# Optimization experiments

Measured on AMD Instinct MI355X. Metric: run time of the kernel, lower is better.

The kernel has to match this reference:

```python
import jax, jax.numpy as jnp
from jax import lax
import numpy as np

D_MODEL = 1024
BATCH = 8
SEQ = 4096
DEPTH = 2
DEC_BATCH = 2
DEC_SEQ = 8192

GRID_W = 64
HEAD_DIM = 64
RW_HEADS = D_MODEL // 256
AT_HEADS = D_MODEL // 128
AT_KV_HEADS = AT_HEADS // 4
AT_GROUP = AT_HEADS // AT_KV_HEADS
ML_HEADS = D_MODEL // 256
RW_W = RW_HEADS * HEAD_DIM
AT_W = AT_HEADS * HEAD_DIM
AT_KV_W = AT_KV_HEADS * HEAD_DIM
ML_W = ML_HEADS * HEAD_DIM
MIX_W = RW_W + AT_W + ML_W
DECAY_LORA = 64
AAA_LORA = 64
GATE_LORA = 128
D_FF = 4 * D_MODEL
Q_BLOCK = 128
ML_CHUNK = 64
ROPE_THETA = 10000.0
NORM_EPS = 1e-6
RW_LN_EPS = 64e-5
RW_COLS = 3 * RW_W + 2 * DECAY_LORA + 2 * AAA_LORA + GATE_LORA
AT_COLS = AT_W + 2 * AT_KV_W
ML_COLS = 4 * ML_W + 4 * ML_HEADS
N_IN = RW_COLS + AT_COLS + ML_COLS


def split_cols(t, sizes):
    idx = np.cumsum(sizes)[:-1].tolist()
    return jnp.split(t, idx, axis=-1)


def rmsnorm(x, g):
    xf = x.astype(jnp.float32)
    y = xf * lax.rsqrt(jnp.mean(xf * xf, axis=-1, keepdims=True) + NORM_EPS)
    return (y * g.astype(jnp.float32)).astype(x.dtype)


def neighbours(y):
    prev = jnp.pad(y[:, :-1], ((0, 0), (1, 0), (0, 0)))
    nxt = jnp.pad(y[:, 1:], ((0, 0), (0, 1), (0, 0)))
    return prev, nxt


def flip_t(t):
    return jnp.flip(t, axis=1)


def rwkv_scan(r, w, k, v, kk, a):
    B, S, H, N = r.shape
    xs = tuple(jnp.moveaxis(t, 1, 0) for t in (r, w, k, v, kk, a))

    def step(st, inp):
        rt, wt, kt, vt, kkt, at = inp
        sa = jnp.einsum('bhij,bhj->bhi', st, -kkt)
        st = st * wt[:, :, None, :] + sa[..., None] * (kkt * at)[:, :, None, :] + vt[..., None] * kt[:, :, None, :]
        yt = jnp.einsum('bhij,bhj->bhi', st, rt)
        return st, yt

    s0 = jnp.zeros((B, H, N, N), jnp.float32)
    _, ys = lax.scan(step, s0, xs)
    return jnp.moveaxis(ys, 0, 1)


def rwkv_mixer(cols, w0, w2, a0, a2, g2, k_k, k_a, r_k, ln_w, ln_b):
    B, S, _ = cols.shape
    r, k, v, wd, ad, gd = split_cols(cols, [RW_W, RW_W, RW_W, 2 * DECAY_LORA, 2 * AAA_LORA, GATE_LORA])
    heads = lambda t: t.reshape(B, S, RW_HEADS, HEAD_DIM)
    kk = heads(k * k_k)
    kk = kk / jnp.maximum(jnp.sqrt(jnp.sum(kk * kk, axis=-1, keepdims=True)), 1e-12)
    g = jax.nn.sigmoid(gd) @ g2
    rh, vh = heads(r), heads(v)
    wkv = 0.0
    bonus = 0.0
    for d in range(2):
        wl = jnp.tanh(wd[..., d * DECAY_LORA:(d + 1) * DECAY_LORA]) @ w2[d]
        decay = jnp.exp(-jnp.exp(-jax.nn.softplus(-(w0[d] + wl)) - 0.5))
        a = jax.nn.sigmoid(a0[d] + ad[..., d * AAA_LORA:(d + 1) * AAA_LORA] @ a2[d])
        kd = heads(k * (1.0 + (a - 1.0) * k_a))
        seq_in = (rh, heads(decay), kd, vh, kk, heads(a))
        if d == 0:
            y_d = rwkv_scan(*seq_in)
        else:
            y_d = flip_t(rwkv_scan(*[flip_t(t) for t in seq_in]))
        wkv = wkv + y_d
        bonus = bonus + jnp.sum(rh * kd * r_k, axis=-1, keepdims=True) * vh
    mu = jnp.mean(wkv, axis=-1, keepdims=True)
    var = jnp.mean(jnp.square(wkv - mu), axis=-1, keepdims=True)
    y = ((wkv - mu) * lax.rsqrt(var + RW_LN_EPS)).reshape(B, S, RW_W) * ln_w + ln_b
    return (y + bonus.reshape(B, S, RW_W)) * g


def rope_tables(seq_len):
    rows = seq_len // GRID_W
    row_idx, col_idx = jnp.meshgrid(jnp.arange(rows), jnp.arange(GRID_W), indexing='ij')
    row = row_idx.reshape(-1).astype(jnp.float32)
    col = col_idx.reshape(-1).astype(jnp.float32)
    n_freq = HEAD_DIM // 4
    inv = ROPE_THETA ** (-jnp.arange(n_freq, dtype=jnp.float32) / n_freq)
    ang_r = row[:, None] * inv
    ang_c = col[:, None] * inv
    ang = jnp.concatenate([ang_r, ang_r, ang_c, ang_c], axis=-1)
    return jnp.cos(ang), jnp.sin(ang)


def rotate_halves(x):
    n_freq = HEAD_DIM // 4
    xs = x.reshape(x.shape[:-1] + (2, 2, n_freq))
    rot = jnp.stack([-xs[..., 1, :], xs[..., 0, :]], axis=-2)
    return rot.reshape(x.shape)


def attention_mixer(cols, q_norm, k_norm, cos, sin):
    B, S, _ = cols.shape
    q, k, v = split_cols(cols, [AT_W, AT_KV_W, AT_KV_W])
    q = rmsnorm(q.reshape(B, S, AT_KV_HEADS, AT_GROUP, HEAD_DIM), q_norm)
    k = rmsnorm(k.reshape(B, S, AT_KV_HEADS, HEAD_DIM), k_norm)
    v = v.reshape(B, S, AT_KV_HEADS, HEAD_DIM)
    q = q * cos[None, :, None, None, :] + rotate_halves(q) * sin[None, :, None, None, :]
    k = k * cos[None, :, None, :] + rotate_halves(k) * sin[None, :, None, :]
    q = q * (HEAD_DIM ** -0.5)
    nq = S // Q_BLOCK
    qb = q.reshape(B, nq, Q_BLOCK, AT_KV_HEADS, AT_GROUP, HEAD_DIM).transpose(1, 0, 2, 3, 4, 5)

    def one_block(q_blk):
        s = jnp.einsum('bqhgd,bkhd->bhgqk', q_blk, k)
        p = jax.nn.softmax(s.astype(jnp.float32), axis=-1)
        return jnp.einsum('bhgqk,bkhd->bqhgd', p, v)

    o = lax.map(one_block, qb)
    return o.transpose(1, 0, 2, 3, 4, 5).reshape(B, S, AT_W)


def mlstm_chunked(q, k, v, ig, lf):
    B, S, H, Dh = q.shape
    L = ML_CHUNK
    nc = S // L
    to_c = lambda t: t.reshape(B, nc, L, H, Dh).transpose(0, 3, 1, 2, 4)
    to_g = lambda t: t.reshape(B, nc, L, H).transpose(0, 3, 1, 2)
    q, k, v = to_c(q), to_c(k), to_c(v)
    ig, lf = to_g(ig), to_g(lf)
    b = jnp.cumsum(lf, axis=-1)
    bL = b[..., -1]
    g = bL[..., None] - b + ig
    mg = jnp.max(g, axis=-1)
    wgt = jnp.exp(g - mg[..., None])
    Kc = jnp.einsum('bhcl,bhcld,bhcle->bhcde', wgt, v, k)
    Nc = jnp.einsum('bhcl,bhcle->bhce', wgt, k)

    def step(carry, inp):
        C, n, m = carry
        bl, mgc, kc, ncc = inp
        m_new = jnp.maximum(bl + m, mgc)
        a1 = jnp.exp(bl + m - m_new)
        a2 = jnp.exp(mgc - m_new)
        C_new = a1[..., None, None] * C + a2[..., None, None] * kc
        n_new = a1[..., None] * n + a2[..., None] * ncc
        return (C_new, n_new, m_new), (C, n, m)

    xs = (jnp.moveaxis(bL, 2, 0), jnp.moveaxis(mg, 2, 0), jnp.moveaxis(Kc, 2, 0), jnp.moveaxis(Nc, 2, 0))
    init = (jnp.zeros((B, H, Dh, Dh), jnp.float32), jnp.zeros((B, H, Dh), jnp.float32), jnp.zeros((B, H), jnp.float32))
    _, (Cp, Np, Mp) = lax.scan(step, init, xs)
    Cp = jnp.moveaxis(Cp, 0, 2)
    Np = jnp.moveaxis(Np, 0, 2)
    Mp = jnp.moveaxis(Mp, 0, 2)
    lower = jnp.tril(jnp.ones((L, L), dtype=bool))
    Dm = jnp.where(lower, b[..., :, None] - b[..., None, :] + ig[..., None, :], -jnp.inf)
    inter = b + Mp[..., None]
    m_t = jnp.maximum(jnp.max(Dm, axis=-1), inter)
    P = jnp.exp(Dm - m_t[..., None]) * jnp.einsum('bhctd,bhcsd->bhcts', q, k)
    sc = jnp.exp(inter - m_t)
    num = jnp.einsum('bhcts,bhcsd->bhctd', P, v) + sc[..., None] * jnp.einsum('bhcde,bhcte->bhctd', Cp, q)
    den = jnp.sum(P, axis=-1) + sc * jnp.einsum('bhce,bhcte->bhct', Np, q)
    h = num / jnp.maximum(jnp.abs(den), jnp.exp(-m_t))[..., None]
    return h.transpose(0, 2, 3, 1, 4).reshape(B, S, H, Dh)


def mlstm_mixer(cols, conv_w, i_bias, f_bias, norm_w):
    B, S, _ = cols.shape
    qk, v, o, ig, fg = split_cols(cols, [2 * ML_W, ML_W, ML_W, 2 * ML_HEADS, 2 * ML_HEADS])
    prev, nxt = neighbours(qk)
    qk = jax.nn.silu(conv_w[0] * prev + conv_w[1] * qk + conv_w[2] * nxt)
    q, k = split_cols(qk, [ML_W, ML_W])
    heads = lambda t: t.reshape(B, S, ML_HEADS, HEAD_DIM)
    q, k, v = heads(q), heads(k) * (HEAD_DIM ** -0.5), heads(v)
    h = 0.0
    for d in range(2):
        ig_d = ig[..., d * ML_HEADS:(d + 1) * ML_HEADS] + i_bias[d]
        lf_d = jax.nn.log_sigmoid(fg[..., d * ML_HEADS:(d + 1) * ML_HEADS] + f_bias[d])
        if d == 0:
            h = h + mlstm_chunked(q, k, v, ig_d, lf_d)
        else:
            h = h + flip_t(mlstm_chunked(flip_t(q), flip_t(k), flip_t(v), flip_t(ig_d), flip_t(lf_d)))
    h = rmsnorm(h, norm_w.reshape(ML_HEADS, HEAD_DIM)).reshape(B, S, ML_W)
    return jax.nn.sigmoid(o) * h


def trunk(x, P):
    S = x.shape[1]
    cos, sin = rope_tables(S)
    for l in range(DEPTH):
        xin = rmsnorm(x, P['norm1_g'][l])
        proj = (xin @ P['w_in'][l]).astype(jnp.float32)
        rw, at, ml = split_cols(proj, [RW_COLS, AT_COLS, ML_COLS])
        prev, nxt = neighbours(rw)
        rw = rw + (0.5 * (prev + nxt) - rw) * P['rw_mu'][l]
        y_rw = rwkv_mixer(rw, P['rw_w0'][l], P['rw_w2'][l], P['rw_a0'][l], P['rw_a2'][l], P['rw_g2'][l],
                          P['rw_kk'][l], P['rw_ka'][l], P['rw_rk'][l], P['rw_lnw'][l], P['rw_lnb'][l])
        y_at = attention_mixer(at, P['at_qn'][l], P['at_kn'][l], cos, sin)
        y_ml = mlstm_mixer(ml, P['ml_conv'][l], P['ml_ib'][l], P['ml_fb'][l], P['ml_nw'][l])
        mix = jnp.concatenate([y_rw, y_at, y_ml], axis=-1).astype(x.dtype)
        h = x + mix @ P['w_out'][l]
        hn = rmsnorm(h, P['norm2_g'][l])
        x = h + jnp.square(jax.nn.relu(hn @ P['mlp_w1'][l])) @ P['mlp_w2'][l]
    return rmsnorm(x, P['final_g'])


def setup_inputs(seed: int = 0) -> dict:
    key = jax.random.key(seed)
    ks = jax.random.split(key, 32)
    f32 = jnp.float32
    nrm = lambda k, shape, s: jax.random.normal(k, shape, f32) * s
    gain = lambda k, shape: 1.0 + 0.02 * jax.random.normal(k, shape, f32)
    f_bias = jnp.broadcast_to(jnp.linspace(3.0, 6.0, ML_HEADS, dtype=f32), (DEPTH, 2, ML_HEADS))
    return {
        "x_prompt": jax.random.normal(ks[0], (BATCH, SEQ, D_MODEL), f32),
        "x_sample": jax.random.normal(ks[1], (DEC_BATCH, DEC_SEQ, D_MODEL), f32),
        "norm1_g": gain(ks[2], (DEPTH, D_MODEL)),
        "w_in": nrm(ks[3], (DEPTH, D_MODEL, N_IN), D_MODEL ** -0.5),
        "rw_mu": jax.random.uniform(ks[4], (DEPTH, RW_COLS), f32),
        "rw_w0": nrm(ks[5], (DEPTH, 2, RW_W), 1.0) + 0.5,
        "rw_w2": nrm(ks[6], (DEPTH, 2, DECAY_LORA, RW_W), 0.3 * DECAY_LORA ** -0.5),
        "rw_a0": nrm(ks[7], (DEPTH, 2, RW_W), 0.1),
        "rw_a2": nrm(ks[8], (DEPTH, 2, AAA_LORA, RW_W), 0.3 * AAA_LORA ** -0.5),
# ... rest of the reference not shown
```

## Files before the change

### kernel.hip

```cpp
#include <hip/hip_runtime.h>
#include <hip/hip_cooperative_groups.h>
#include <cstdio>
#include <cstdint>
namespace cg = cooperative_groups;
namespace pg8 {
#define PG8_LAS __attribute__((address_space(3)))
typedef unsigned short bf16_t;
typedef short bf16x8 __attribute__((ext_vector_type(8)));
typedef float f32x4 __attribute__((ext_vector_type(4)));
typedef unsigned u32x4 __attribute__((ext_vector_type(4)));
constexpr int BM = 256, BK = 64, HALF = 128, HTB = HALF * BK * 2  , STAGE_BYTES = 8 * HTB, NXCD = 8, WGM = 8;

__host__ __device__ __forceinline__ int lds_byte(int r, int c) { const int st = (r >> 4) * 2 + (c >> 5), rr = r & 15, cc = c & 31, ob = rr * 64 + cc * 2; return st * 1024 + (ob ^ (((ob >> 9) & 1) << 5)); }
__host__ __device__ __forceinline__ void stage_rc(int b, int& R, int& C) { const int st = b / 1024, sb = b % 1024, swz = sb ^ (((sb >> 9) & 1) << 5); R = (st >> 1) * 16 + swz / 64; C = (st & 1) * 32 + (swz % 64) / 2; }
__host__ __device__ __forceinline__ int perm32(int rho) { const int n = rho >> 4, i = rho & 15; return 8 * (i >> 2) + 4 * n + (i & 3); }

struct Unit { int pm, pn; };
struct Gemm { const bf16_t* A; const bf16_t* Bt; int M, N, K; };

struct StaticOrder {
    int nM, nN, nwg, G, c;
    __host__ __device__ void init(int M, int N, int G_, int c_) { nM = M / BM; nN = N / BM; nwg = nM * nN; G = G_; c = c_; }
    __host__ __device__ bool next(int i, Unit& u) const {
        const long L = (long)i * G + c; if (L >= nwg) return false;
// ... 200 lines not shown
        sum = 0u; cnt = 0u; mine = 0u;
#pragma unroll
        for (unsigned j = 0; j < 16; ++j) { const unsigned c = xb_ld(&bar[XB_XCNT(j)]); sum += c; cnt += (c > 0u) ? 1u : 0u; mine = (j == x) ? c : mine; }
        if (sum == G) break;
        __builtin_amdgcn_s_sleep(1);
        if ((++sp & 255u) == 0u) { if (xb_ld(&bar[XB_TMO])) break; if (sp > XB_SPIN_CAP) { atomicAdd(&bar[XB_TMO], 1u); break; } }
    }
    nloc = mine > 0u ? mine : 1u; nx = cnt > 0u ? cnt : 1u;
}

__device__ __forceinline__ void xcd_barrier(const XcdBarrier& b) {
    asm volatile("s_waitcnt vmcnt(0)" ::: "memory");
    __syncthreads();
    if (threadIdx.x == 0) {
        unsigned* bar = b.bar;
        __builtin_amdgcn_s_waitcnt(0);
        unsigned nloc = b.st[0], nx = b.st[1];
        if (nloc == 0u) { xcd_barrier_complete(bar, b.x, nloc, nx); b.st[0] = nloc; b.st[1] = nx; }
        const unsigned old = xb_add(&bar[XB_XSUB(b.x)], 1u);
        const unsigned gen = old / nloc;
        if (old + 1u == (gen + 1u) * nloc) {
            __builtin_amdgcn_fence(__ATOMIC_RELEASE, "agent");
            asm volatile("s_waitcnt vmcnt(0)" ::: "memory");
            const unsigned og = xb_add(&bar[XB_TOP], 1u);
            const unsigned tg = og / nx;
            if (og + 1u == (tg + 1u) * nx) xb_add(&bar[XB_TOPGEN], 1u);
            else XB_SPIN(xb_ld(&bar[XB_TOPGEN]) == tg, bar);
            __builtin_amdgcn_fence(__ATOMIC_ACQUIRE, "agent");
            xb_add(&bar[XB_XGEN(b.x)], 1u);
            asm volatile("s_waitcnt vmcnt(0)" ::: "memory");
        } else {
            XB_SPIN(xb_ld(&bar[XB_XGEN(b.x)]) == gen, bar);
            __builtin_amdgcn_fence(__ATOMIC_ACQUIRE, "agent");
            asm volatile("s_waitcnt vmcnt(0)" ::: "memory");
        }
    }
    __syncthreads();
}

struct EpiProj {
    static constexpr bool PERM = true, AFTER_DRAIN = false;
    bf16_t* O; const float* ss;
    DI void operator()(const pg8::f32x4 (&acc)[2][2][4][2], const pg8::Unit& u, int wr, int wc, int fr, int fq) const {
        const int row0 = u.pm * 256 + wr * 64 + fr, col0 = u.pn * 256 + wc * 32 + 8 * fq;
#pragma unroll
        for (int ai = 0; ai < 2; ++ai)
#pragma unroll
            for (int m = 0; m < 4; ++m) {
                const int row = row0 + ai * 128 + m * 16;
                const float rs = rsqrtf(ss[row] * (1.f / 1024.f) + 1e-6f);
                bf16_t* rp = O + (size_t)row * NPROJ + col0;
#pragma unroll
                for (int bj = 0; bj < 2; ++bj) {
                    pg8::f32x4 v0 = acc[ai][bj][m][0] * rs, v1 = acc[ai][bj][m][1] * rs;
                    u32x4 w; w.x = cvtpk(v0[0], v0[1]); w.y = cvtpk(v0[2], v0[3]); w.z = cvtpk(v1[0], v1[1]); w.w = cvtpk(v1[2], v1[3]);
                    *(u32x4*)(rp + bj * 128) = w;
                }
            }
    }
};
struct EpiRelu2 {
    static constexpr bool PERM = true, AFTER_DRAIN = false;
    bf16_t* O; const float* ss;
    DI void operator()(const pg8::f32x4 (&acc)[2][2][4][2], const pg8::Unit& u, int wr, int wc, int fr, int fq) const {
        const int row0 = u.pm * 256 + wr * 64 + fr, col0 = u.pn * 256 + wc * 32 + 8 * fq;
#pragma unroll
        for (int ai = 0; ai < 2; ++ai)
#pragma unroll
            for (int m = 0; m < 4; ++m) {
                const int row = row0 + ai * 128 + m * 16;
                const float rs = rsqrtf(ss[row] * (1.f / 1024.f) + 1e-6f);
                bf16_t* rp = O + (size_t)row * HFF + col0;
#pragma unroll
                for (int bj = 0; bj < 2; ++bj) {
                    pg8::f32x4 v0 = acc[ai][bj][m][0] * rs, v1 = acc[ai][bj][m][1] * rs;
#pragma unroll
                    for (int j = 0; j < 4; ++j) { float a = fmaxf(v0[j], 0.f); v0[j] = a * a; float b = fmaxf(v1[j], 0.f); v1[j] = b * b; }
                    u32x4 w; w.x = cvtpk(v0[0], v0[1]); w.y = cvtpk(v0[2], v0[3]); w.z = cvtpk(v1[0], v1[1]); w.w = cvtpk(v1[2], v1[3]);
                    *(u32x4*)(rp + bj * 128) = w;
                }
            }
    }
};
template <bool WRITE_HB, bool DO_SS, bool FIRST = false> struct EpiRes {
    static constexpr bool PERM = true, AFTER_DRAIN = false;
    float* X; bf16_t* HB; float* ss; const float* xin0; const float* xin1;
    DI void operator()(const pg8::f32x4 (&acc)[2][2][4][2], const pg8::Unit& u, int wr, int wc, int fr, int fq) const {
        const int row0 = u.pm * 256 + wr * 64 + fr, col0 = u.pn * 256 + wc * 32 + 8 * fq;
#pragma unroll
        for (int ai = 0; ai < 2; ++ai)
#pragma unroll
            for (int m = 0; m < 4; ++m) {
                const int row = row0 + ai * 128 + m * 16;
                float* xp = X + (size_t)row * DM + col0;
                const float* rp = FIRST ? ((row < 32768 ? xin0 + (size_t)row * DM : xin1 + (size_t)(row - 32768) * DM) + col0) : xp;
                float sq = 0.f;
#pragma unroll
                for (int bj = 0; bj < 2; ++bj) {
                    pg8::f32x4 a0 = *(const pg8::f32x4*)(rp + bj * 128), a1 = *(const pg8::f32x4*)(rp + bj * 128 + 4);
                    a0 += acc[ai][bj][m][0]; a1 += acc[ai][bj][m][1];
                    *(pg8::f32x4*)(xp + bj * 128) = a0; *(pg8::f32x4*)(xp + bj * 128 + 4) = a1;
                    if (WRITE_HB) { u32x4 w; w.x = cvtpk(a0[0], a0[1]); w.y = cvtpk(a0[2], a0[3]); w.z = cvtpk(a1[0], a1[1]); w.w = cvtpk(a1[2], a1[3]);
                        *(u32x4*)(HB + (size_t)row * DM + col0 + bj * 128) = w; }
                    if (DO_SS) sq += a0[0] * a0[0] + a0[1] * a0[1] + a0[2] * a0[2] + a0[3] * a0[3] + a1[0] * a1[0] + a1[1] * a1[1] + a1[2] * a1[2] + a1[3] * a1[3];
                }
                if (DO_SS) { sq += __shfl_xor(sq, 16); sq += __shfl_xor(sq, 32); if (fq == 0) atomicAdd(ss + row, sq); }
            }
    }
};

DI void transpose_tile(const float* src, int N, int nvalid, const float* gain, bf16_t* dst, int K, int kt, int nt, LAS float* tile, int tid) {
    const int a = tid & 63, b8 = tid >> 6;
#pragma unroll
    for (int i = 0; i < 8; ++i) { const int k = b8 + 8 * i, n = nt * 64 + a; float v = (n < nvalid) ? src[(size_t)(kt * 64 + k) * N + n] : 0.f; if (gain) v *= gain[kt * 64 + k]; tile[k * 65 + a] = v; }
    __syncthreads();
#pragma unroll
    for (int i = 0; i < 8; ++i) { const int n = b8 + 8 * i; dst[(size_t)(nt * 64 + n) * K + kt * 64 + a] = f2bf(tile[a * 65 + n]); }
    __syncthreads();
}
DI void convert_tile(const KP& p, int it, LAS float* tile, int tid) {
    {
        const int l = it / 3072; int r = it % 3072;
        const float* src; const float* gain; bf16_t* dst; int N, nvalid, K, kt, nt;
        if (r < 768) { src = p.in[3] + (size_t)l * 1024 * NIN; N = NIN; nvalid = NIN; K = 1024; gain = p.in[2] + l * 1024; dst = (bf16_t*)(p.ws + WS_WIN) + (size_t)l * NPROJ * 1024; kt = r / 48; nt = r % 48; }
        else if (r < 1024) { r -= 768; src = p.in[21] + (size_t)l * 1024 * 1024; N = 1024; nvalid = 1024; K = 1024; gain = nullptr; dst = (bf16_t*)(p.ws + WS_WOUT) + (size_t)l * 1024 * 1024; kt = r / 16; nt = r % 16; }
        else if (r < 2048) { r -= 1024; src = p.in[23] + (size_t)l * 1024 * 4096; N = 4096; nvalid = 4096; K = 1024; gain = p.in[22] + l * 1024; dst = (bf16_t*)(p.ws + WS_W1) + (size_t)l * 4096 * 1024; kt = r / 64; nt = r % 64; }
        else { r -= 2048; const int h = r / 512; r %= 512; src = p.in[24] + (size_t)l * 4096 * 1024 + (size_t)h * 2048 * 1024; N = 1024; nvalid = 1024; K = 2048; gain = nullptr;
               dst = (bf16_t*)(p.ws + WS_W2) + (size_t)l * 2 * 1024 * 2048 + (size_t)h * 1024 * 2048; kt = r / 16; nt = r % 16; }
        transpose_tile(src, N, nvalid, gain, dst, K, kt, nt, tile, tid);
    }
}
DI void p0_phase(const KP& p, LAS unsigned char* lds, int tid, int G, int bid) {
    LAS float* tile = (LAS float*)lds;
    for (int it = bid; it < 768; it += G) convert_tile(p, it, tile, tid);
    const int wave = tid >> 6, lane = tid & 63;
    float* ss = (float*)(p.ws + WS_SS);
    bf16_t* xb = (bf16_t*)(p.ws + WS_X1);
    for (int row = bid * 8 + wave; row < T; row += G * 8) {
        const float* xs = (row < 32768) ? p.in[0] + (size_t)row * DM : p.in[1] + (size_t)(row - 32768) * DM;
        float sq = 0.f;
#pragma unroll
        for (int j = 0; j < 4; ++j) {
            const int c = (j * 64 + lane) * 4;
            const f32x4 v = *(const f32x4*)(xs + c);
            u32x2 w; w.x = cvtpk(v[0], v[1]); w.y = cvtpk(v[2], v[3]);
            *(u32x2*)(xb + (size_t)row * DM + c) = w;
            sq += v[0] * v[0] + v[1] * v[1] + v[2] * v[2] + v[3] * v[3];
        }
#pragma unroll
        for (int o = 32; o >= 1; o >>= 1) sq += __shfl_xor(sq, o);
        if (lane == 0) ss[row] = sq;
    }
    for (int i = bid * NTHR + tid; i < 4 * T; i += G * NTHR) ss[T + i] = 0.f;
    if (bid == 0) {
        if (tid < 64) ((unsigned*)(p.ws + WS_CNT))[tid] = 0u;
        float2* tab = (float2*)(p.ws + WS_TAB);
        for (int idx = tid; idx < 2048; idx += NTHR) { const int pos = idx >> 4, f = idx & 15; const float inv = powf(10000.f, -(float)f / 16.f); const float ang = (float)pos * inv; tab[idx] = make_float2(cosf(ang), sinf(ang)); }
    }
}

DI void prep_phase(const KP& p, int l, LAS unsigned char* lds, int tid, int G, int bid) {
    bf16_t* proj = (bf16_t*)(p.ws + WS_R);
    bf16_t* vT = (bf16_t*)(p.ws + WS_VT);
    const float2* tab = (const float2*)(p.ws + WS_TAB);
    const float* qn = p.in[15] + l * 64; const float* kn = p.in[16] + l * 64;
    const int wave = tid >> 6, lane = tid & 63, g = lane >> 4, li = lane & 15;
    LAS bf16_t* vts = (LAS bf16_t*)lds;
    for (int unit = bid; unit < T / 64; unit += G) {
        const int tok0 = unit * 64;
        for (int i = 0; i < 8; ++i) {
            const int tok = tok0 + wave * 8 + i; int len; const int st = tok_seq_start(tok, len); const int pos = tok - st; const int prow = pos >> 6, pcol = pos & 63;
#pragma unroll
            for (int it = 0; it < 3; ++it) {
                const bool act = (it < 2) || (g < 2);
                const int colbase = (it < 2) ? C_AQ + (it * 4 + g) * 64 : C_AK + (g & 1) * 64;
                const float* wn = (it < 2) ? qn : kn;
                bf16_t* ptr = proj + (size_t)tok * NPROJ + colbase + li * 4;
                const u32x2 raw = *(const u32x2*)ptr;
                float x[4] = {bflo(raw.x), bfhi(raw.x), bflo(raw.y), bfhi(raw.y)};
                float sq = x[0] * x[0] + x[1] * x[1] + x[2] * x[2] + x[3] * x[3];
                sq = red16(sq);
                const float rinv = rsqrtf(sq * (1.f / 64.f) + 1e-6f);
                const f32x4 w4 = *(const f32x4*)(wn + li * 4);
                const int idx = (li >> 3) ? pcol : prow; const bool second = (li >> 2) & 1;
                const float scale = (it < 2) ? 0.125f * 1.4426950408889634f : 1.f;
                float o[4];
#pragma unroll
                for (int j = 0; j < 4; ++j) {
                    const float y = x[j] * rinv * w4[j];
                    const float pr = __shfl_xor(y, 4);
                    const int f = (li * 4 + j) & 15;
                    const float2 cs = tab[idx * 16 + f];
                    o[j] = (second ? (y * cs.x + pr * cs.y) : (y * cs.x - pr * cs.y)) * scale;
                }
                if (act) { u32x2 w; w.x = cvtpk(o[0], o[1]); w.y = cvtpk(o[2], o[3]); *(u32x2*)ptr = w; }
            }
        }
#pragma unroll
        for (int i = 0; i < 2; ++i) { const int idx = tid + NTHR * i; const int tl = idx >> 4, c8 = (idx & 15) * 8;
            const u32x4 v = *(const u32x4*)(proj + (size_t)(tok0 + tl) * NPROJ + C_AV + c8); *(LAS u32x4*)(vts + tl * 136 + c8) = v; }
        __syncthreads();
        { const int c = tid >> 2, tq = tid & 3; unsigned w[8];
#pragma unroll
          for (int j = 0; j < 8; ++j) { const unsigned lo = vts[(tq * 16 + 2 * j) * 136 + c], hi = vts[(tq * 16 + 2 * j + 1) * 136 + c]; w[j] = lo | (hi << 16); }
          u32x4 a = {w[0], w[1], w[2], w[3]}, b = {w[4], w[5], w[6], w[7]};
          bf16_t* dp = vT + (size_t)c * T + tok0 + tq * 16; *(u32x4*)dp = a; *(u32x4*)(dp + 8) = b; }
        __syncthreads();
    }
}

DI void attn_unit(const KP& p, int l, int unit, LAS unsigned char* lds, int tid) {
    const float* qnw = p.in[15] + l * 64; const float* knw = p.in[16] + l * 64;
    const bf16_t* proj = (const bf16_t*)(p.ws + WS_R);
    const bf16_t* vT = (const bf16_t*)(p.ws + WS_VT);
    bf16_t* mix = (bf16_t*)(p.ws + WS_X1);
    int seq, kvh, qt;
    if (unit < 512) { seq = 8 + (unit >> 8); const int r = unit & 255; kvh = r >> 7; qt = r & 127; }
    else { const int u2 = unit - 512; seq = u2 >> 7; const int r = u2 & 127; kvh = r >> 6; qt = r & 63; }
    int start, len; seq_info(seq, start, len);
    const int nk = len >> 6;
    const int wave = tid >> 6, lane = tid & 63, r32 = lane & 31, hh = lane >> 5;
    const int head = kvh * 4 + (wave >> 1);
    const int q0 = start + qt * 64 + (wave & 1) * 32;
    bf16x8 qf[4];
    { const bf16_t* qp = proj + (size_t)(q0 + r32) * NPROJ + C_AQ + head * 64 + hh * 8;
#pragma unroll
      for (int ks = 0; ks < 4; ++ks) qf[ks] = *(const bf16x8*)(qp + ks * 16); }
    f32x16 o0 = zero16(), o1 = zero16();
    float lsum = 0.f;
    f32x16 sinit;
    { float mq = fabsf(qnw[lane]), mk = fabsf(knw[lane]);
#pragma unroll
      for (int o = 32; o >= 1; o >>= 1) { mq = fmaxf(mq, __shfl_xor(mq, o)); mk = fmaxf(mk, __shfl_xor(mk, o)); }
      const float bnd = 64.f * 0.125f * 1.4426950408889634f * 1.01f * mq * mk;
#pragma unroll
      for (int i = 0; i < 16; ++i) sinit[i] = -bnd; }
    const int lrow = tid >> 3, lseg = tid & 7;
    const bf16_t* kptr = proj + (size_t)(start + lrow) * NPROJ + C_AK + kvh * 64 + lseg * 8;
    const bf16_t* vptr = vT + (size_t)(kvh * 64 + lrow) * T + start + lseg * 8;
    const int lds_off = lrow * 144 + lseg * 16;
    u32x4 kreg = *(const u32x4*)kptr, vreg = *(const u32x4*)vptr;
    *(LAS u32x4*)(lds + lds_off) = kreg; *(LAS u32x4*)(lds + 9216 + lds_off) = vreg;
    __syncthreads();
    for (int j = 0; j < nk; ++j) {
        const bool more = (j + 1 < nk);
        if (more) { kreg = *(const u32x4*)(kptr + (size_t)(j + 1) * 64 * NPROJ); vreg = *(const u32x4*)(vptr + (j + 1) * 64); }
        LAS unsigned char* Ks = lds + (j & 1) * 18432; LAS unsigned char* Vs = Ks + 9216;
        f32x16 s0 = sinit, s1 = sinit;
#pragma unroll
        for (int ks = 0; ks < 4; ++ks) {
            const bf16x8 a0 = *(const LAS bf16x8*)(Ks + r32 * 144 + (ks * 16 + hh * 8) * 2);
            const bf16x8 a1 = *(const LAS bf16x8*)(Ks + (32 + r32) * 144 + (ks * 16 + hh * 8) * 2);
            s0 = MFMA32(a0, qf[ks], s0); s1 = MFMA32(a1, qf[ks], s1);
        }
        float rs = 0.f;
#pragma unroll
        for (int i = 0; i < 16; ++i) { s0[i] = __builtin_amdgcn_exp2f(s0[i]); rs += s0[i]; }
#pragma unroll
        for (int i = 0; i < 16; ++i) { s1[i] = __builtin_amdgcn_exp2f(s1[i]); rs += s1[i]; }
        lsum += rs;
#pragma unroll
        for (int mb = 0; mb < 2; ++mb)
#pragma unroll
            for (int s = 0; s < 2; ++s) {
                u32x4 pk;
                if (mb == 0) { pk.x = cvtpk(s0[8 * s], s0[8 * s + 1]); pk.y = cvtpk(s0[8 * s + 2], s0[8 * s + 3]); pk.z = cvtpk(s0[8 * s + 4], s0[8 * s + 5]); pk.w = cvtpk(s0[8 * s + 6], s0[8 * s + 7]); }
                else         { pk.x = cvtpk(s1[8 * s], s1[8 * s + 1]); pk.y = cvtpk(s1[8 * s + 2], s1[8 * s + 3]); pk.z = cvtpk(s1[8 * s + 4], s1[8 * s + 5]); pk.w = cvtpk(s1[8 * s + 6], s1[8 * s + 7]); }
                const bf16x8 pb = __builtin_bit_cast(bf16x8, pk);
                const int keyoff = 32 * mb + 16 * s + 4 * hh;
                { const s16x4 lo = *(const LAS s16x4*)(Vs + r32 * 144 + keyoff * 2), hi = *(const LAS s16x4*)(Vs + r32 * 144 + (keyoff + 8) * 2);
                  const bf16x8 va = __builtin_shufflevector(lo, hi, 0, 1, 2, 3, 4, 5, 6, 7); o0 = MFMA32(va, pb, o0); }
                { const s16x4 lo = *(const LAS s16x4*)(Vs + (32 + r32) * 144 + keyoff * 2), hi = *(const LAS s16x4*)(Vs + (32 + r32) * 144 + (keyoff + 8) * 2);
                  const bf16x8 va = __builtin_shufflevector(lo, hi, 0, 1, 2, 3, 4, 5, 6, 7); o1 = MFMA32(va, pb, o1); }
            }
        if (more) { LAS unsigned char* Kn = lds + ((j + 1) & 1) * 18432; *(LAS u32x4*)(Kn + lds_off) = kreg; *(LAS u32x4*)(Kn + 9216 + lds_off) = vreg; }
        __syncthreads();
    }
    lsum += __shfl_xor(lsum, 32);
    const float inv = 1.f / lsum;
    bf16_t* op = mix + (size_t)(q0 + r32) * DM + 256 + head * 64;
#pragma unroll
    for (int g4 = 0; g4 < 4; ++g4) {
        u32x2 w0; w0.x = cvtpk(o0[4 * g4] * inv, o0[4 * g4 + 1] * inv); w0.y = cvtpk(o0[4 * g4 + 2] * inv, o0[4 * g4 + 3] * inv);
        *(u32x2*)(op + 8 * g4 + 4 * hh) = w0;
        u32x2 w1; w1.x = cvtpk(o1[4 * g4] * inv, o1[4 * g4 + 1] * inv); w1.y = cvtpk(o1[4 * g4 + 2] * inv, o1[4 * g4 + 3] * inv);
        *(u32x2*)(op + 32 + 8 * g4 + 4 * hh) = w1;
    }
}

constexpr int RW_BUF = 49152, RW_XR = 0, RW_XKD = 8192, RW_XV = 16384, RW_WLW = 24576, RW_ALB = 32768, RW_KKN = 40960, RW_YO = 98304, RW_XWD = 106496, RW_XAD = 111104,
              RW_W2T = 115712, RW_A2T = 124928, RW_CD = 134144, SLOT_OFF = 134400;
#define RW_BAR() asm volatile("s_waitcnt lgkmcnt(0)\n\ts_barrier" ::: "memory")
#define RW_DECODE(i_) const int t = (pt >> 4) + 16 * ((i_) / 5), c4 = (pt & 15) * 4; constexpr int gi = (i_) % 5; \
            const int col = (gi == 0) ? C_R + h * 64 + c4 : (gi == 1) ? C_K + h * 64 + c4 : (gi == 2) ? C_V + h * 64 + c4 : (gi == 3) ? C_WD + dir * 64 + c4 : C_AD + dir * 64 + c4;
#define RW_ISSUE1(chx, i_) { RW_DECODE(i_) \
            const int n = (chx) * 32 + t; const int pos = dir ? (len - 1 - n) : n; \
            const bf16_t* bp = proj + (size_t)(start + pos) * NPROJ + col; \
            rc[i_] = *(const u32x2*)bp; rp_[i_] = (u32x2){0u, 0u}; rn[i_] = (u32x2){0u, 0u}; \
            if (pos > 0) rp_[i_] = *(const u32x2*)(bp - NPROJ); \
            if (pos < len - 1) rn[i_] = *(const u32x2*)(bp + NPROJ); }
#define RW_ISSUE(chx) do { RW_ISSUE1(chx, 0) RW_ISSUE1(chx, 1) RW_ISSUE1(chx, 2) RW_ISSUE1(chx, 3) RW_ISSUE1(chx, 4) RW_ISSUE1(chx, 5) RW_ISSUE1(chx, 6) RW_ISSUE1(chx, 7) RW_ISSUE1(chx, 8) RW_ISSUE1(chx, 9) } while (0)
#define RW_CONV1(i_) { RW_DECODE(i_) \
            const f32x4 m4 = mureg[gi]; \
            f32x4 x = {bflo(rc[i_].x), bfhi(rc[i_].x), bflo(rc[i_].y), bfhi(rc[i_].y)}; \
            const f32x4 pn = {bflo(rp_[i_].x) + bflo(rn[i_].x), bfhi(rp_[i_].x) + bfhi(rn[i_].x), bflo(rp_[i_].y) + bflo(rn[i_].y), bfhi(rp_[i_].y) + bfhi(rn[i_].y)}; \
            x = x + (0.5f * pn - x) * m4; \
            if (gi < 3) { LAS float* dst = (gi == 0) ? XR : (gi == 1) ? XKD : XV; *(LAS f32x4*)(dst + t * 64 + c4) = x; } \
            else if (gi == 3) { \
                _Pragma("unroll") for (int j = 0; j < 4; ++j) { const float e = __expf(2.f * x[j]); x[j] = 1.f - 2.f * frcp(e + 1.f); } \
                u32x2 w; w.x = cvtpk(x[0], x[1]); w.y = cvtpk(x[2], x[3]); *(LAS u32x2*)(XWD + t * 72 + c4) = w; } \
            else { u32x2 w; w.x = cvtpk(x[0], x[1]); w.y = cvtpk(x[2], x[3]); *(LAS u32x2*)(XAD + t * 72 + c4) = w; } }
DI void rwkv_job(const KP& p, int l, int job, LAS unsigned char* lds, int tid) {
    int seq, h, dir, rpart; constexpr int nrows = 32;
    { int j = job; if (j < 32) { seq = 8 + (j >> 4); } else { j -= 32; seq = j >> 4; } h = (j >> 2) & 3; dir = (j >> 1) & 1; rpart = j & 1; }
    int start, len; seq_info(seq, start, len);
    const bf16_t* proj = (const bf16_t*)(p.ws + WS_R);
    bf16_t* mix = (bf16_t*)(p.ws + WS_X1);
    bf16_t* yb = (bf16_t*)(p.ws + WS_YB);
    float* cdot = (float*)(p.ws + WS_CDOT);
    const float* mu = p.in[4] + l * 1152;
    const int wave = tid >> 6, lane = tid & 63, r32 = lane & 31, hh = lane >> 5;
    LAS bf16_t* XWD = (LAS bf16_t*)(lds + RW_XWD); LAS bf16_t* XAD = (LAS bf16_t*)(lds + RW_XAD);
    LAS bf16_t* W2T = (LAS bf16_t*)(lds + RW_W2T); LAS bf16_t* A2T = (LAS bf16_t*)(lds + RW_A2T);
    { const float* w2 = p.in[6] + (size_t)((l * 2 + dir) * 64) * 256 + h * 64; const float* a2 = p.in[8] + (size_t)((l * 2 + dir) * 64) * 256 + h * 64;
#pragma unroll
      for (int i = 0; i < 8; ++i) { const int idx = tid + NTHR * i; const int mm = idx >> 6, c = idx & 63; W2T[c * 72 + mm] = f2bf(w2[mm * 256 + c]); A2T[c * 72 + mm] = f2bf(a2[mm * 256 + c]); } }
    const int nch = len >> 5;
    __syncthreads();
    if (tid < 256) {
        const int srow = tid >> 3, sj = (tid & 7) * 8;
        f32x4 Sa = {0.f, 0.f, 0.f, 0.f}, Sb = {0.f, 0.f, 0.f, 0.f};
        RW_BAR(); RW_BAR(); RW_BAR();
#define RW_LD(dst, arr, tt) const f32x4 dst##a = *(const LAS f32x4*)((arr) + (tt) * 64 + sj), dst##b = *(const LAS f32x4*)((arr) + (tt) * 64 + sj + 4)
        for (int ch = 0; ch < nch; ++ch) {
            LAS unsigned char* B = lds + (ch & 1) * RW_BUF;
            LAS float* XR = (LAS float*)(B + RW_XR); LAS float* XKD = (LAS float*)(B + RW_XKD); LAS float* XV = (LAS float*)(B + RW_XV);
            LAS float* WLW = (LAS float*)(B + RW_WLW); LAS float* ALB = (LAS float*)(B + RW_ALB); LAS float* KKN = (LAS float*)(B + RW_KKN);
            LAS float* YO = (LAS float*)(lds + RW_YO + (ch & 1) * 4096);
            f32x4 wa = *(const LAS f32x4*)(WLW + sj), wb = *(const LAS f32x4*)(WLW + sj + 4), ka = *(const LAS f32x4*)(KKN + sj), kb = *(const LAS f32x4*)(KKN + sj + 4);
            f32x4 ba = *(const LAS f32x4*)(ALB + sj), bb = *(const LAS f32x4*)(ALB + sj + 4), da = *(const LAS f32x4*)(XKD + sj), db = *(const LAS f32x4*)(XKD + sj + 4);
            f32x4 ra = *(const LAS f32x4*)(XR + sj), rb = *(const LAS f32x4*)(XR + sj + 4);
            float v = XV[rpart * 32 + srow];
#pragma unroll 2
            for (int t = 0; t < 32; ++t) {
                const int tn = (t < 31) ? t + 1 : 31;
                RW_LD(wn, WLW, tn); RW_LD(kn, KKN, tn); RW_LD(bn, ALB, tn); RW_LD(dn, XKD, tn); RW_LD(rn_, XR, tn);
                const float vn = XV[tn * 64 + rpart * 32 + srow];
                const f32x4 pa = Sa * ka + Sb * kb;
                float sa = (pa[0] + pa[1]) + (pa[2] + pa[3]);
                sa = -red8(sa);
                Sa = Sa * wa + sa * ba + v * da;
                Sb = Sb * wb + sa * bb + v * db;
                const f32x4 py = Sa * ra + Sb * rb;
                float y = (py[0] + py[1]) + (py[2] + py[3]);
                y = red8(y);
                if ((tid & 7) == 0) YO[t * 32 + srow] = y;
                wa = wna; wb = wnb; ka = kna; kb = knb; ba = bna; bb = bnb; da = dna; db = dnb; ra = rn_a; rb = rn_b; v = vn;
                if (t == 19 || t == 23) RW_BAR();
            }
// ... 302 lines not shown
    __syncthreads();
    for (int unit = bid; unit < T / 64; unit += G) {
        const int tok0 = unit * 64;
        int len; const int st = tok_seq_start(tok0, len);
#pragma unroll
        for (int i = 0; i < 4; ++i) {
            const int q = tid + NTHR * i; const int t = q >> 5, c4 = (q & 31) * 4; const int tok = tok0 + t; const int pos = tok - st;
            const bf16_t* bp = proj + (size_t)tok * NPROJ + C_GD + c4;
            const u32x2 cu = *(const u32x2*)bp; u32x2 pv = {0u, 0u}, nv = {0u, 0u};
            if (pos > 0) pv = *(const u32x2*)(bp - NPROJ);
            if (pos < len - 1) nv = *(const u32x2*)(bp + NPROJ);
            const f32x4 m4 = *(const f32x4*)(mu + C_GD + c4);
            float x[4] = {bflo(cu.x), bfhi(cu.x), bflo(cu.y), bfhi(cu.y)};
            const float pn[4] = {bflo(pv.x) + bflo(nv.x), bfhi(pv.x) + bfhi(nv.x), bflo(pv.y) + bflo(nv.y), bfhi(pv.y) + bfhi(nv.y)};
#pragma unroll
            for (int j = 0; j < 4; ++j) x[j] = sigmoidf_(x[j] + (0.5f * pn[j] - x[j]) * m4[j]);
            u32x2 w; w.x = cvtpk(x[0], x[1]); w.y = cvtpk(x[2], x[3]); *(LAS u32x2*)(AS + t * 136 + c4) = w;
        }
        __syncthreads();
        {
            const int hd = wave & 3, tb = wave >> 2;
            f32x16 a0 = zero16(), a1 = zero16();
#pragma unroll
            for (int ks = 0; ks < 8; ++ks) {
                const bf16x8 a = *(const LAS bf16x8*)(AS + (tb * 32 + r32) * 136 + ks * 16 + hh * 8);
                const bf16x8 b0 = *(const LAS bf16x8*)(G2T + (hd * 64 + r32) * 136 + ks * 16 + hh * 8);
                const bf16x8 b1 = *(const LAS bf16x8*)(G2T + (hd * 64 + 32 + r32) * 136 + ks * 16 + hh * 8);
                a0 = MFMA32(a, b0, a0); a1 = MFMA32(a, b1, a1);
            }
#pragma unroll
            for (int i = 0; i < 16; ++i) { const int t = tb * 32 + crow(i, hh); GO[t * 264 + hd * 64 + r32] = f2bf(a0[i]); GO[t * 264 + hd * 64 + 32 + r32] = f2bf(a1[i]); }
        }
        __syncthreads();
#pragma unroll 1
        for (int it = 0; it < 8; ++it) {
            const int task = tid + NTHR * it; const int grp = task >> 4, li = task & 15; const int t = grp >> 2, hd = grp & 3; const int c4 = li * 4;
            const int tok = tok0 + t; const int pos = tok - st;
            {
                const u32x2 yf = *(const u32x2*)(mix + (size_t)tok * DM + hd * 64 + c4), ybv = *(const u32x2*)(yb + (size_t)tok * 256 + hd * 64 + c4);
                float x[4] = {bflo(yf.x) + bflo(ybv.x), bfhi(yf.x) + bfhi(ybv.x), bflo(yf.y) + bflo(ybv.y), bfhi(yf.y) + bfhi(ybv.y)};
                const float mean = red16(x[0] + x[1] + x[2] + x[3]) * (1.f / 64.f);
                float vs = 0.f;
#pragma unroll
                for (int j = 0; j < 4; ++j) { x[j] -= mean; vs += x[j] * x[j]; }
                const float rstd = rsqrtf(red16(vs) * (1.f / 64.f) + 64e-5f);
                const bf16_t* bp = proj + (size_t)tok * NPROJ + C_V + hd * 64 + c4;
                const u32x2 cu = *(const u32x2*)bp; u32x2 pv = {0u, 0u}, nv = {0u, 0u};
                if (pos > 0) pv = *(const u32x2*)(bp - NPROJ);
                if (pos < len - 1) nv = *(const u32x2*)(bp + NPROJ);
                const f32x4 m4 = *(const f32x4*)(mu + C_V + hd * 64 + c4);
                float v[4] = {bflo(cu.x), bfhi(cu.x), bflo(cu.y), bfhi(cu.y)};
                const float pn[4] = {bflo(pv.x) + bflo(nv.x), bfhi(pv.x) + bfhi(nv.x), bflo(pv.y) + bflo(nv.y), bfhi(pv.y) + bfhi(nv.y)};
                const f32x2 cdv = *(const f32x2*)(cdot + ((size_t)tok * 4 + hd) * 2);
                const float cds = cdv.x + cdv.y;
                const f32x4 lw = *(const f32x4*)(lnw + hd * 64 + c4), lb = *(const f32x4*)(lnb + hd * 64 + c4);
                const u32x2 gv = *(const LAS u32x2*)(GO + t * 264 + hd * 64 + c4);
                const float g[4] = {bflo(gv.x), bfhi(gv.x), bflo(gv.y), bfhi(gv.y)};
                float o[4];
#pragma unroll
                for (int j = 0; j < 4; ++j) { const float vsft = v[j] + (0.5f * pn[j] - v[j]) * m4[j]; o[j] = (x[j] * rstd * lw[j] + lb[j] + cds * vsft) * g[j]; }
                u32x2 w; w.x = cvtpk(o[0], o[1]); w.y = cvtpk(o[2], o[3]); *(u32x2*)(mix + (size_t)tok * DM + hd * 64 + c4) = w;
            }
            {
                const u32x2 hf = *(const u32x2*)(mix + (size_t)tok * DM + 768 + hd * 64 + c4), hb = *(const u32x2*)(hbp + (size_t)tok * 256 + hd * 64 + c4);
                const float x[4] = {bflo(hf.x) + bflo(hb.x), bfhi(hf.x) + bfhi(hb.x), bflo(hf.y) + bflo(hb.y), bfhi(hf.y) + bfhi(hb.y)};
                const float ms = red16(x[0] * x[0] + x[1] * x[1] + x[2] * x[2] + x[3] * x[3]) * (1.f / 64.f);
                const float rinv = rsqrtf(ms + 1e-6f);
                const u32x2 ov = *(const u32x2*)(proj + (size_t)tok * NPROJ + C_MO + hd * 64 + c4);
                const float og[4] = {bflo(ov.x), bfhi(ov.x), bflo(ov.y), bfhi(ov.y)};
                const f32x4 nwv = *(const f32x4*)(nw + hd * 64 + c4);
                float o[4];
#pragma unroll
                for (int j = 0; j < 4; ++j) o[j] = sigmoidf_(og[j]) * x[j] * rinv * nwv[j];
                u32x2 w; w.x = cvtpk(o[0], o[1]); w.y = cvtpk(o[2], o[3]); *(u32x2*)(mix + (size_t)tok * DM + 768 + hd * 64 + c4) = w;
            }
        }
        __syncthreads();
    }
}

DI void final_phase(const KP& p, int tid, int G, int bid) {
    const float* ss = (const float*)(p.ws + WS_SS) + 4 * T;
    const float* g = p.in[25];
    for (size_t i = (size_t)bid * NTHR + tid; i < (size_t)T * 256; i += (size_t)G * NTHR) {
        const int row = (int)(i >> 8), c = (int)(i & 255) * 4;
        const float rs = rsqrtf(ss[row] * (1.f / 1024.f) + 1e-6f);
        f32x4 v = *(const f32x4*)(p.out + i * 4); const f32x4 gv = *(const f32x4*)(g + c);
        v[0] *= rs * gv[0]; v[1] *= rs * gv[1]; v[2] *= rs * gv[2]; v[3] *= rs * gv[3];
        *(f32x4*)(p.out + i * 4) = v;
    }
}

__global__ void __launch_bounds__(NTHR, 2) fwd_kernel(KP p) {
    extern __shared__ __attribute__((aligned(16))) unsigned char lds_raw[];
    LAS unsigned char* lds = (LAS unsigned char*)lds_raw;
    cg::grid_group grid = cg::this_grid();
    int tid = threadIdx.x; const int G = gridDim.x, bid = blockIdx.x;
#define LAUNDER() asm volatile("" : "+v"(tid))
    float* ss = (float*)(p.ws + WS_SS);
    bf16_t* X1 = (bf16_t*)(p.ws + WS_X1);
    bf16_t* PROJ = (bf16_t*)(p.ws + WS_R);
    bf16_t* HB = (bf16_t*)(p.ws + WS_R);
    bf16_t* HID = (bf16_t*)(p.ws + WS_HID);

        LAUNDER();
    volatile LAS unsigned* bst = (volatile LAS unsigned*)(lds + SLOT_OFF + 16);
    if (tid == 0) { bst[0] = 0u; bst[1] = 0u; }
    __syncthreads();
    const XcdBarrier xbar = xcd_barrier_post((unsigned*)(p.ws + WS_BAR), bst);
#define GSYNC() xcd_barrier(xbar)
    p0_phase(p, lds, tid, G, bid);
    grid.sync();
#ifdef PROBE_SYNC20
    for (int i = 0; i < 20; ++i) GSYNC();
#endif
#ifdef PROBE_P0X2
    LAUNDER(); p0_phase(p, lds, tid, G, bid);
    GSYNC();
#endif
#ifdef PROBE_SYNC10
    for (int i = 0; i < 10; ++i) GSYNC();
#endif
    for (int l = 0; l < 2; ++l) {
        {
            pg8::Gemm g{X1, (const bf16_t*)(p.ws + WS_WIN) + (size_t)l * NPROJ * 1024, T, NPROJ, 1024}; pg8::StaticOrder S; S.init(T, NPROJ, G, bid);
            EpiProj E{PROJ, ss + (2 * l) * T};
            pg8::gemm_phase<EpiProj, pg8::StaticOrder, true, true>(lds, g, S, E);
#ifdef PROBE_P1X2
            GSYNC();
            pg8::gemm_phase<EpiProj, pg8::StaticOrder, true, true>(lds, g, S, E);
#endif
        }
        GSYNC();
        LAUNDER();
        prep_phase(p, l, lds, tid, G, bid);
        GSYNC();
        LAUNDER();
        mixers_phase(p, l, l, lds, tid, G, bid);
#ifdef PROBE_MIX2
        GSYNC(); LAUNDER();
        mixers_phase(p, l, l + 2, lds, tid, G, bid);
#endif
        GSYNC();
        LAUNDER();
        post_phase(p, l, lds, tid, G, bid);
        GSYNC();
        {
            pg8::Gemm g{X1, (const bf16_t*)(p.ws + WS_WOUT) + (size_t)l * 1024 * 1024, T, DM, 1024}; pg8::StaticOrder S; S.init(T, DM, G, bid);
            if (l == 0) { EpiRes<true, true, true> E{p.out, HB, ss + (2 * l + 1) * T, p.in[0], p.in[1]}; pg8::gemm_phase<EpiRes<true, true, true>, pg8::StaticOrder, true, true>(lds, g, S, E); }
            else { EpiRes<true, true> E{p.out, HB, ss + (2 * l + 1) * T, nullptr, nullptr}; pg8::gemm_phase<EpiRes<true, true>, pg8::StaticOrder, true, true>(lds, g, S, E); }
        }
        GSYNC();
        for (int hf = 0; hf < 2; ++hf) {
            {
                pg8::Gemm g{HB, (const bf16_t*)(p.ws + WS_W1) + (size_t)l * 4096 * 1024 + (size_t)hf * HFF * 1024, T, HFF, 1024}; pg8::StaticOrder S; S.init(T, HFF, G, bid);
                EpiRelu2 E{HID, ss + (2 * l + 1) * T};
                pg8::gemm_phase<EpiRelu2, pg8::StaticOrder, true, true>(lds, g, S, E);
            }
            GSYNC();
            {
                pg8::Gemm g{HID, (const bf16_t*)(p.ws + WS_W2) + (size_t)l * 2 * 1024 * 2048 + (size_t)hf * 1024 * 2048, T, DM, HFF}; pg8::StaticOrder S; S.init(T, DM, G, bid);
                if (hf == 0) { EpiRes<false, false> E{p.out, nullptr, nullptr, nullptr, nullptr}; pg8::gemm_phase<EpiRes<false, false>, pg8::StaticOrder, true, true>(lds, g, S, E); }
                else { EpiRes<true, true> E{p.out, X1, ss + (2 * l + 2) * T, nullptr, nullptr}; pg8::gemm_phase<EpiRes<true, true>, pg8::StaticOrder, true, true>(lds, g, S, E); }
            }
            GSYNC();
        }
    }
        LAUNDER();
    final_phase(p, tid, G, bid);
}

extern "C" void kernel_launch(void* const* d_in, const int* in_sizes, int n_in, void* d_out, int out_size, void* d_ws, size_t ws_size, hipStream_t stream) {
    static int grid_blocks = 0;
    if (grid_blocks == 0) {
        if (n_in != 26 || out_size != T * DM || ws_size < WS_END) { fprintf(stderr, "kernel_launch: unexpected shapes (n_in %d out %d ws %zu)\n", n_in, out_size, ws_size); grid_blocks = -1; return; }
        int dev = 0, cus = 0, per_cu = 0;
        hipGetDevice(&dev);
        hipDeviceGetAttribute(&cus, hipDeviceAttributeMultiprocessorCount, dev);
        hipFuncSetAttribute((const void*)fwd_kernel, hipFuncAttributeMaxDynamicSharedMemorySize, LDS_BYTES);
        hipOccupancyMaxActiveBlocksPerMultiprocessor(&per_cu, (const void*)fwd_kernel, NTHR, LDS_BYTES);
        if (per_cu < 1) per_cu = 1;
        grid_blocks = cus * per_cu;
        (void)hipGetLastError();
    }
    if (grid_blocks < 0) return;
    KP p{};
    for (int i = 0; i < 26; ++i) p.in[i] = (const float*)d_in[i];
    p.out = (float*)d_out; p.ws = (unsigned char*)d_ws;
    (void)hipMemsetAsync((char*)d_ws + WS_BAR, 0, 16384, stream);
    void* args[] = {&p};
    hipError_t e = hipLaunchCooperativeKernel((const void*)fwd_kernel, dim3(grid_blocks), dim3(NTHR), args, LDS_BYTES, stream);
    if (e != hipSuccess) fprintf(stderr, "cooperative launch failed: %s (grid %d)\n", hipGetErrorString(e), grid_blocks);
}
```

Measured before the change: 6.568 ms.

## Store first MLP-down partial in bf16 and deepen prefetch across several phases

The first half of the MLP down-projection now writes its partial sum as bf16 into a scratch buffer instead of read-modify-writing the fp32 residual. The second half adds that partial back while updating the residual, which saves one fp32 round trip but rounds the partial to bf16. Separately, the input-conversion, rotary, and final-norm loops now batch several rows' loads ahead of their use. The attention loop prefetches K/V two blocks ahead and replaces __syncthreads with an explicit waitcnt plus barrier.

```diff
diff --git a/kernel.hip b/kernel.hip
--- a/kernel.hip
+++ b/kernel.hip
@@ -306,7 +306,26 @@
             }
     }
 };
-template <bool WRITE_HB, bool DO_SS, bool FIRST = false> struct EpiRes {
+struct EpiPart {
+    static constexpr bool PERM = true, AFTER_DRAIN = false;
+    bf16_t* O;
+    DI void operator()(const pg8::f32x4 (&acc)[2][2][4][2], const pg8::Unit& u, int wr, int wc, int fr, int fq) const {
+        const int row0 = u.pm * 256 + wr * 64 + fr, col0 = u.pn * 256 + wc * 32 + 8 * fq;
+#pragma unroll
+        for (int ai = 0; ai < 2; ++ai)
+#pragma unroll
+            for (int m = 0; m < 4; ++m) {
+                bf16_t* rp = O + (size_t)(row0 + ai * 128 + m * 16) * DM + col0;
+#pragma unroll
+                for (int bj = 0; bj < 2; ++bj) {
+                    const pg8::f32x4 v0 = acc[ai][bj][m][0], v1 = acc[ai][bj][m][1];
+                    u32x4 w; w.x = cvtpk(v0[0], v0[1]); w.y = cvtpk(v0[2], v0[3]); w.z = cvtpk(v1[0], v1[1]); w.w = cvtpk(v1[2], v1[3]);
+                    *(u32x4*)(rp + bj * 128) = w;
+                }
+            }
+    }
+};
+template <bool WRITE_HB, bool DO_SS, bool FIRST = false, bool PART = false> struct EpiRes {
     static constexpr bool PERM = true, AFTER_DRAIN = false;
     float* X; bf16_t* HB; float* ss; const float* xin0; const float* xin1;
     DI void operator()(const pg8::f32x4 (&acc)[2][2][4][2], const pg8::Unit& u, int wr, int wc, int fr, int fq) const {
@@ -323,6 +342,8 @@
                 for (int bj = 0; bj < 2; ++bj) {
                     pg8::f32x4 a0 = *(const pg8::f32x4*)(rp + bj * 128), a1 = *(const pg8::f32x4*)(rp + bj * 128 + 4);
                     a0 += acc[ai][bj][m][0]; a1 += acc[ai][bj][m][1];
+                    if (PART) { const u32x4 pw = *(const u32x4*)(HB + (size_t)row * DM + col0 + bj * 128);
+                        a0[0] += bflo(pw.x); a0[1] += bfhi(pw.x); a0[2] += bflo(pw.y); a0[3] += bfhi(pw.y); a1[0] += bflo(pw.z); a1[1] += bfhi(pw.z); a1[2] += bflo(pw.w); a1[3] += bfhi(pw.w); }
                     *(pg8::f32x4*)(xp + bj * 128) = a0; *(pg8::f32x4*)(xp + bj * 128 + 4) = a1;
                     if (WRITE_HB) { u32x4 w; w.x = cvtpk(a0[0], a0[1]); w.y = cvtpk(a0[2], a0[3]); w.z = cvtpk(a1[0], a1[1]); w.w = cvtpk(a1[2], a1[3]);
                         *(u32x4*)(HB + (size_t)row * DM + col0 + bj * 128) = w; }
@@ -360,20 +381,30 @@
     const int wave = tid >> 6, lane = tid & 63;
     float* ss = (float*)(p.ws + WS_SS);
     bf16_t* xb = (bf16_t*)(p.ws + WS_X1);
-    for (int row = bid * 8 + wave; row < T; row += G * 8) {
-        const float* xs = (row < 32768) ? p.in[0] + (size_t)row * DM : p.in[1] + (size_t)(row - 32768) * DM;
-        float sq = 0.f;
-#pragma unroll
-        for (int j = 0; j < 4; ++j) {
-            const int c = (j * 64 + lane) * 4;
-            const f32x4 v = *(const f32x4*)(xs + c);
-            u32x2 w; w.x = cvtpk(v[0], v[1]); w.y = cvtpk(v[2], v[3]);
-            *(u32x2*)(xb + (size_t)row * DM + c) = w;
-            sq += v[0] * v[0] + v[1] * v[1] + v[2] * v[2] + v[3] * v[3];
-        }
-#pragma unroll
-        for (int o = 32; o >= 1; o >>= 1) sq += __shfl_xor(sq, o);
-        if (lane == 0) ss[row] = sq;
+    for (int row0 = (bid * 8 + wave) * 2; row0 < T; row0 += G * 8 * 2) {
+        f32x4 v[2][4];
+#pragma unroll
+        for (int r = 0; r < 2; ++r) {
+            const int row = row0 + r;
+            const float* xs = (row < 32768) ? p.in[0] + (size_t)row * DM : p.in[1] + (size_t)(row - 32768) * DM;
+#pragma unroll
+            for (int j = 0; j < 4; ++j) v[r][j] = *(const f32x4*)(xs + (j * 64 + lane) * 4);
+        }
+#pragma unroll
+        for (int r = 0; r < 2; ++r) {
+            const int row = row0 + r;
+            float sq = 0.f;
+#pragma unroll
+            for (int j = 0; j < 4; ++j) {
+                const f32x4 x = v[r][j];
+                u32x2 w; w.x = cvtpk(x[0], x[1]); w.y = cvtpk(x[2], x[3]);
+                *(u32x2*)(xb + (size_t)row * DM + (j * 64 + lane) * 4) = w;
+                sq += x[0] * x[0] + x[1] * x[1] + x[2] * x[2] + x[3] * x[3];
+            }
+#pragma unroll
+            for (int o = 32; o >= 1; o >>= 1) sq += __shfl_xor(sq, o);
+            if (lane == 0) ss[row] = sq;
+        }
     }
     for (int i = bid * NTHR + tid; i < 4 * T; i += G * NTHR) ss[T + i] = 0.f;
     if (bid == 0) {
@@ -392,6 +423,17 @@
     LAS bf16_t* vts = (LAS bf16_t*)lds;
     for (int unit = bid; unit < T / 64; unit += G) {
         const int tok0 = unit * 64;
+        u32x2 raw[8][3];
+#pragma unroll
+        for (int i = 0; i < 8; ++i) {
+            const int tok = tok0 + wave * 8 + i;
+#pragma unroll
+            for (int it = 0; it < 3; ++it) {
+                const int colbase = (it < 2) ? C_AQ + (it * 4 + g) * 64 : C_AK + (g & 1) * 64;
+                raw[i][it] = *(const u32x2*)(proj + (size_t)tok * NPROJ + colbase + li * 4);
+            }
+        }
+#pragma unroll
         for (int i = 0; i < 8; ++i) {
             const int tok = tok0 + wave * 8 + i; int len; const int st = tok_seq_start(tok, len); const int pos = tok - st; const int prow = pos >> 6, pcol = pos & 63;
 #pragma unroll
@@ -400,8 +442,8 @@
                 const int colbase = (it < 2) ? C_AQ + (it * 4 + g) * 64 : C_AK + (g & 1) * 64;
                 const float* wn = (it < 2) ? qn : kn;
                 bf16_t* ptr = proj + (size_t)tok * NPROJ + colbase + li * 4;
-                const u32x2 raw = *(const u32x2*)ptr;
-                float x[4] = {bflo(raw.x), bfhi(raw.x), bflo(raw.y), bfhi(raw.y)};
+                const u32x2 rw = raw[i][it];
+                float x[4] = {bflo(rw.x), bfhi(rw.x), bflo(rw.y), bfhi(rw.y)};
                 float sq = x[0] * x[0] + x[1] * x[1] + x[2] * x[2] + x[3] * x[3];
                 sq = red16(sq);
                 const float rinv = rsqrtf(sq * (1.f / 64.f) + 1e-6f);
@@ -465,10 +507,12 @@
     const int lds_off = lrow * 144 + lseg * 16;
     u32x4 kreg = *(const u32x4*)kptr, vreg = *(const u32x4*)vptr;
     *(LAS u32x4*)(lds + lds_off) = kreg; *(LAS u32x4*)(lds + 9216 + lds_off) = vreg;
+    kreg = *(const u32x4*)(kptr + (size_t)64 * NPROJ); vreg = *(const u32x4*)(vptr + 64);
+    u32x4 kreg2 = kreg, vreg2 = vreg;
     __syncthreads();
     for (int j = 0; j < nk; ++j) {
         const bool more = (j + 1 < nk);
-        if (more) { kreg = *(const u32x4*)(kptr + (size_t)(j + 1) * 64 * NPROJ); vreg = *(const u32x4*)(vptr + (j + 1) * 64); }
+        if (j + 2 < nk) { kreg2 = *(const u32x4*)(kptr + (size_t)(j + 2) * 64 * NPROJ); vreg2 = *(const u32x4*)(vptr + (j + 2) * 64); }
         LAS unsigned char* Ks = lds + (j & 1) * 18432; LAS unsigned char* Vs = Ks + 9216;
         f32x16 s0 = sinit, s1 = sinit;
 #pragma unroll
@@ -498,7 +542,8 @@
                   const bf16x8 va = __builtin_shufflevector(lo, hi, 0, 1, 2, 3, 4, 5, 6, 7); o1 = MFMA32(va, pb, o1); }
             }
         if (more) { LAS unsigned char* Kn = lds + ((j + 1) & 1) * 18432; *(LAS u32x4*)(Kn + lds_off) = kreg; *(LAS u32x4*)(Kn + 9216 + lds_off) = vreg; }
-        __syncthreads();
+        asm volatile("s_waitcnt lgkmcnt(0)\n\ts_barrier" ::: "memory");
+        kreg = kreg2; vreg = vreg2;
     }
     lsum += __shfl_xor(lsum, 32);
     const float inv = 1.f / lsum;
@@ -967,12 +1012,22 @@
 DI void final_phase(const KP& p, int tid, int G, int bid) {
     const float* ss = (const float*)(p.ws + WS_SS) + 4 * T;
     const float* g = p.in[25];
-    for (size_t i = (size_t)bid * NTHR + tid; i < (size_t)T * 256; i += (size_t)G * NTHR) {
-        const int row = (int)(i >> 8), c = (int)(i & 255) * 4;
-        const float rs = rsqrtf(ss[row] * (1.f / 1024.f) + 1e-6f);
-        f32x4 v = *(const f32x4*)(p.out + i * 4); const f32x4 gv = *(const f32x4*)(g + c);
-        v[0] *= rs * gv[0]; v[1] *= rs * gv[1]; v[2] *= rs * gv[2]; v[3] *= rs * gv[3];
-        *(f32x4*)(p.out + i * 4) = v;
+    const int wave = tid >> 6, lane = tid & 63;
+    f32x4 gv[4];
+#pragma unroll
+    for (int j = 0; j < 4; ++j) gv[j] = *(const f32x4*)(g + (j * 64 + lane) * 4);
+    for (int row = (bid * 8 + wave) * 4; row < T; row += G * 8 * 4) {
+        f32x4 v[4][4]; float rs[4];
+#pragma unroll
+        for (int r = 0; r < 4; ++r) {
+            rs[r] = rsqrtf(ss[row + r] * (1.f / 1024.f) + 1e-6f);
+#pragma unroll
+            for (int j = 0; j < 4; ++j) v[r][j] = *(const f32x4*)(p.out + (size_t)(row + r) * DM + (j * 64 + lane) * 4);
+        }
+#pragma unroll
+        for (int r = 0; r < 4; ++r)
+#pragma unroll
+            for (int j = 0; j < 4; ++j) *(f32x4*)(p.out + (size_t)(row + r) * DM + (j * 64 + lane) * 4) = v[r][j] * rs[r] * gv[j];
     }
 }
 
@@ -1045,8 +1100,8 @@
             GSYNC();
             {
                 pg8::Gemm g{HID, (const bf16_t*)(p.ws + WS_W2) + (size_t)l * 2 * 1024 * 2048 + (size_t)hf * 1024 * 2048, T, DM, HFF}; pg8::StaticOrder S; S.init(T, DM, G, bid);
-                if (hf == 0) { EpiRes<false, false> E{p.out, nullptr, nullptr, nullptr, nullptr}; pg8::gemm_phase<EpiRes<false, false>, pg8::StaticOrder, true, true>(lds, g, S, E); }
-                else { EpiRes<true, true> E{p.out, X1, ss + (2 * l + 2) * T, nullptr, nullptr}; pg8::gemm_phase<EpiRes<true, true>, pg8::StaticOrder, true, true>(lds, g, S, E); }
+                if (hf == 0) { EpiPart E{X1}; pg8::gemm_phase<EpiPart, pg8::StaticOrder, true, true>(lds, g, S, E); }
+                else { EpiRes<true, true, false, true> E{p.out, X1, ss + (2 * l + 2) * T, nullptr, nullptr}; pg8::gemm_phase<EpiRes<true, true, false, true>, pg8::StaticOrder, true, true>(lds, g, S, E); }
             }
             GSYNC();
         }
```

After: 6.509 ms. About the same (-0.9%).
